# Kernel optimization log

Hardware: AMD Instinct MI355X
Metric: run time of the kernel (lower is better)

The kernel has to match this reference:

```python
"""Four-layer conditioned hybrid decoder trunk.

Even layers: one combined input projection whose columns are split between a
Griffin recurrent block (width-4 causal depthwise conv + RG-LRU, GeLU gate
branch) and an xLSTM mLSTM matrix-memory block (chunkwise-parallel,
exponential input gate, sigmoid forget gate, running-max stabiliser). The two
head-group outputs are concatenated and mapped back by one output projection.
Odd layers: stick-breaking attention (no softmax, no positional encoding,
strictly causal), swept in 128-query blocks over the causal key prefix.
Every token mixer is followed by a SwiGLU FFN. Every sub-layer is pre-RMSNorm
with adaLN shift/scale/gate from the per-sequence conditioning vector c.

Inputs:  x (BATCH, SEQ, D_MODEL) float32, c (BATCH, D_MODEL) float32, weights.
Output:  (BATCH, SEQ, D_MODEL).
"""
import jax, jax.numpy as jnp
from jax import lax
import numpy as np

D_MODEL = 2048
BATCH = 2
SEQ = 4096
DEPTH = 4

MIX_WIDTH = D_MODEL
EPS = 1e-6
LRU_WIDTH = MIX_WIDTH // 2
LRU_BLOCKS = 8
LRU_BLOCK_W = LRU_WIDTH // LRU_BLOCKS
CONV_W = 4
LRU_C = 8.0
MLSTM_WIDTH = MIX_WIDTH // 2
MLSTM_HEADS = 4
MLSTM_DV = MLSTM_WIDTH // MLSTM_HEADS
MLSTM_DK = MLSTM_DV // 2
MLSTM_QK = MLSTM_HEADS * MLSTM_DK
MLSTM_CHUNK = 128
AB_IN = 2 * LRU_WIDTH + 2 * MLSTM_QK + 2 * MLSTM_WIDTH + 2 * MLSTM_HEADS
SB_HEADS = 16
SB_HEAD_DIM = MIX_WIDTH // SB_HEADS
SB_BLOCK = 128
FFN_HIDDEN = ((8 * D_MODEL // 3 + 255) // 256) * 256


def rmsnorm(x, g):
    xf = x.astype(jnp.float32)
    y = xf * lax.rsqrt(jnp.mean(xf * xf, axis=-1, keepdims=True) + EPS)
    return (y * g.astype(jnp.float32)).astype(x.dtype)


def causal_depthwise_conv(x, w, b):
    C = x.shape[-1]
    y = lax.conv_general_dilated(x, w[:, None, :], window_strides=(1,), padding=[(CONV_W - 1, 0)],
                                 dimension_numbers=("NWC", "WIO", "NWC"), feature_group_count=C)
    return y + b


def _linear_recurrence_combine(e1, e2):
    a1, b1 = e1
    a2, b2 = e2
    return a1 * a2, a2 * b1 + b2


def rglru(x, gate_w, gate_b, lam):
    B, S, _ = x.shape
    xb = x.reshape(B, S, LRU_BLOCKS, LRU_BLOCK_W)
    g = jnp.einsum("bsnd,gnde->gbsne", xb, gate_w).reshape(2, B, S, LRU_WIDTH) + gate_b[:, None, None, :]
    r = jax.nn.sigmoid(g[0])
    i = jax.nn.sigmoid(g[1])
    log_a = LRU_C * r * jax.nn.log_sigmoid(lam)
    a = jnp.exp(log_a)
    u = jnp.sqrt(-jnp.expm1(2.0 * log_a)) * (i * x)
    _, h = lax.associative_scan(_linear_recurrence_combine, (a, u), axis=1)
    return h


def mlstm_chunkwise(q, k, v, ig, fg):
    B, S, H, _ = q.shape
    L = MLSTM_CHUNK
    NC = S // L

    def chunks(t):
        t = t.reshape((B, NC, L, H) + t.shape[3:])
        return jnp.moveaxis(jnp.moveaxis(t, 1, 0), 3, 2)

    qc = chunks(q)
    kc = chunks(k * (MLSTM_DK ** -0.5))
    vc = chunks(v)
    lic = chunks(ig)
    lfc = chunks(jax.nn.log_sigmoid(fg))
    causal = jnp.tril(jnp.ones((L, L), dtype=bool))

    def step(carry, xs):
        C, n, m = carry
        qb, kb, vb, li, lf = xs
        bcum = jnp.cumsum(lf, axis=-1)
        Dm = jnp.where(causal, bcum[..., :, None] - bcum[..., None, :] + li[..., None, :], -jnp.inf)
        m_inter = bcum + m[..., None]
        m_t = jnp.maximum(m_inter, jnp.max(Dm, axis=-1))
        w_intra = jnp.exp(Dm - m_t[..., None])
        w_inter = jnp.exp(m_inter - m_t)
        s = jnp.einsum("bhtd,bhsd->bhts", qb, kb) * w_intra
        num = jnp.einsum("bhts,bhsv->bhtv", s, vb) + w_inter[..., None] * jnp.einsum("bhvd,bhtd->bhtv", C, qb)
        den = jnp.sum(s, axis=-1) + w_inter * jnp.einsum("bhd,bhtd->bht", n, qb)
        h = num / jnp.maximum(jnp.abs(den), jnp.exp(-m_t))[..., None]
        b_last = bcum[..., -1]
        gk = b_last[..., None] - bcum + li
        m_new = jnp.maximum(b_last + m, jnp.max(gk, axis=-1))
        decay = jnp.exp(b_last + m - m_new)
        wk = jnp.exp(gk - m_new[..., None])
        C_new = decay[..., None, None] * C + jnp.einsum("bhs,bhsv,bhsd->bhvd", wk, vb, kb)
        n_new = decay[..., None] * n + jnp.einsum("bhs,bhsd->bhd", wk, kb)
        return (C_new, n_new, m_new), h

    init = (jnp.zeros((B, H, MLSTM_DV, MLSTM_DK), jnp.float32),
            jnp.zeros((B, H, MLSTM_DK), jnp.float32),
            jnp.zeros((B, H), jnp.float32))
    _, hs = lax.scan(step, init, (qc, kc, vc, lic, lfc))
    return jnp.transpose(hs, (1, 0, 3, 2, 4)).reshape(B, S, H, MLSTM_DV)


def rglru_mlstm_mixer(h, w_in, w_out, conv_w, conv_b, gate_w, gate_b, lam, m_gate_b, m_norm_g):
    B, S, _ = h.shape
    f32 = jnp.float32
    proj = (h @ w_in).astype(f32)
    cuts = np.cumsum([LRU_WIDTH, LRU_WIDTH, MLSTM_QK, MLSTM_QK, MLSTM_WIDTH, MLSTM_WIDTH, MLSTM_HEADS])
    xa, ya, q, k, v, o, ig, fg = jnp.split(proj, cuts, axis=-1)
    xa = causal_depthwise_conv(xa, conv_w.astype(f32), conv_b.astype(f32))
    out_a = rglru(xa, gate_w.astype(f32), gate_b.astype(f32), lam.astype(f32)) * jax.nn.gelu(ya)
    mgb = m_gate_b.astype(f32)
    hb = mlstm_chunkwise(q.reshape(B, S, MLSTM_HEADS, MLSTM_DK), k.reshape(B, S, MLSTM_HEADS, MLSTM_DK),
                         v.reshape(B, S, MLSTM_HEADS, MLSTM_DV), ig + mgb[0], fg + mgb[1])
    hb = hb * lax.rsqrt(jnp.mean(hb * hb, axis=-1, keepdims=True) + EPS)
    hb = hb * m_norm_g.astype(f32).reshape(MLSTM_HEADS, MLSTM_DV)
    out_b = hb.reshape(B, S, MLSTM_WIDTH) * jax.nn.sigmoid(o)
    mix = jnp.concatenate([out_a, out_b], axis=-1).astype(h.dtype)
    return mix @ w_out


def _stick_breaking_block(qb, kp, vp, start):
    z = jnp.einsum("bhtd,bhsd->bhts", qb, kp) * (SB_HEAD_DIM ** -0.5)
    t_idx = start + jnp.arange(qb.shape[2])
    s_idx = jnp.arange(kp.shape[2])
    mask = s_idx[None, :] < t_idx[:, None]
    log_omb = jnp.where(mask, -jax.nn.softplus(z), 0.0)
    rev = lax.cumsum(log_omb, axis=3, reverse=True)
    log_A = jax.nn.log_sigmoid(z) + (rev - log_omb)
    A = jnp.where(mask, jnp.exp(log_A), 0.0)
    return jnp.einsum("bhts,bhsd->bhtd", A, vp)


def stick_breaking_mixer(h, w_qkv, w_out):
    B, S, _ = h.shape
    qkv = (h @ w_qkv).astype(jnp.float32).reshape(B, S, 3, SB_HEADS, SB_HEAD_DIM)
    qkv = jnp.transpose(qkv, (2, 0, 3, 1, 4))
    q, k, v = qkv[0], qkv[1], qkv[2]
    outs = []
    for start in range(0, S, SB_BLOCK):
        end = start + SB_BLOCK
        outs.append(_stick_breaking_block(q[:, :, start:end], k[:, :, :end], v[:, :, :end], start))
    o = jnp.concatenate(outs, axis=2)
    o = jnp.transpose(o, (0, 2, 1, 3)).reshape(B, S, SB_HEADS * SB_HEAD_DIM).astype(h.dtype)
    return o @ w_out


def swiglu(h, w1, w3, w2):
    return (jax.nn.silu(h @ w1) * (h @ w3)) @ w2


def setup_inputs(seed: int = 0) -> dict:
    key = jax.random.key(seed)
    ks = jax.random.split(key, 24)
    f32 = jnp.float32
    ne, no = (DEPTH + 1) // 2, DEPTH // 2

    def nrm(k, shape, scale):
        return jax.random.normal(k, shape, f32) * scale

    u = jax.random.uniform(ks[13], (ne, LRU_WIDTH), f32, 0.9, 0.999)
    mlstm_gate_b = jnp.stack([nrm(ks[14], (ne, MLSTM_HEADS), 0.1),
                              jax.random.uniform(ks[15], (ne, MLSTM_HEADS), f32, 3.0, 6.0)], axis=1)
    return {
        "x": nrm(ks[0], (BATCH, SEQ, D_MODEL), 1.0),
        "c": nrm(ks[1], (BATCH, D_MODEL), 1.0),
        "ada_w": nrm(ks[2], (DEPTH, 2, D_MODEL, 3 * D_MODEL), 0.5 * D_MODEL ** -0.5),
        "ada_b": nrm(ks[3], (DEPTH, 2, 3 * D_MODEL), 0.02),
        "norm_g": 1.0 + nrm(ks[4], (DEPTH, 2, D_MODEL), 0.02),
        "final_g": 1.0 + nrm(ks[5], (D_MODEL,), 0.02),
        "ffn_w1": nrm(ks[6], (DEPTH, D_MODEL, FFN_HIDDEN), D_MODEL ** -0.5),
        "ffn_w3": nrm(ks[7], (DEPTH, D_MODEL, FFN_HIDDEN), D_MODEL ** -0.5),
        "ffn_w2": nrm(ks[8], (DEPTH, FFN_HIDDEN, D_MODEL), FFN_HIDDEN ** -0.5),
        "ab_w_in": nrm(ks[9], (ne, D_MODEL, AB_IN), D_MODEL ** -0.5),
        "ab_w_out": nrm(ks[10], (ne, MIX_WIDTH, D_MODEL), MIX_WIDTH ** -0.5),
        "lru_conv_w": nrm(ks[11], (ne, CONV_W, LRU_WIDTH), CONV_W ** -0.5),
        "lru_conv_b": nrm(ks[12], (ne, LRU_WIDTH), 0.02),
        "lru_gate_w": nrm(ks[16], (ne, 2, LRU_BLOCKS, LRU_BLOCK_W, LRU_BLOCK_W), LRU_BLOCK_W ** -0.5),
        "lru_gate_b": nrm(ks[17], (ne, 2, LRU_WIDTH), 0.02),
        "lru_lambda": jnp.log(u) - jnp.log1p(-u),
        "mlstm_gate_b": mlstm_gate_b,
        "mlstm_norm_g": 1.0 + nrm(ks[18], (ne, MLSTM_WIDTH), 0.02),
        "sb_w_qkv": nrm(ks[19], (no, D_MODEL, 3 * SB_HEADS * SB_HEAD_DIM), D_MODEL ** -0.5),
        "sb_w_out": nrm(ks[20], (no, SB_HEADS * SB_HEAD_DIM, D_MODEL), (SB_HEADS * SB_HEAD_DIM) ** -0.5),
    }


def reference(x, c, ada_w, ada_b, norm_g, final_g, ffn_w1, ffn_w3, ffn_w2,
              ab_w_in, ab_w_out, lru_conv_w, lru_conv_b, lru_gate_w, lru_gate_b, lru_lambda,
              mlstm_gate_b, mlstm_norm_g, sb_w_qkv, sb_w_out):
    c_act = jax.nn.silu(c)
    for layer in range(DEPTH):
        j = layer // 2
        shift, scale, gate = jnp.split(c_act @ ada_w[layer, 0] + ada_b[layer, 0], 3, axis=-1)
        hn = rmsnorm(x, norm_g[layer, 0]) * (1.0 + scale[:, None, :]) + shift[:, None, :]
        if layer % 2 == 0:
            y = rglru_mlstm_mixer(hn, ab_w_in[j], ab_w_out[j], lru_conv_w[j], lru_conv_b[j],
                                  lru_gate_w[j], lru_gate_b[j], lru_lambda[j],
                                  mlstm_gate_b[j], mlstm_norm_g[j])
        else:
            y = stick_breaking_mixer(hn, sb_w_qkv[j], sb_w_out[j])
        x = x + gate[:, None, :] * y
        shift, scale, gate = jnp.split(c_act @ ada_w[layer, 1] + ada_b[layer, 1], 3, axis=-1)
        hn = rmsnorm(x, norm_g[layer, 1]) * (1.0 + scale[:, None, :]) + shift[:, None, :]
        x = x + gate[:, None, :] * swiglu(hn, ffn_w1[layer], ffn_w3[layer], ffn_w2[layer])
    return rmsnorm(x, final_g)
```

## Files before the change

kernel.hip:

```cpp
#include <hip/hip_runtime.h>
#include <cstdio>
#include <cstdint>

#ifndef CONV_KA_V
#define CONV_KA_V 2
#define CONV_KB_V 2
#endif
constexpr int NWAVES = 8;
constexpr int BATCH = 2, SEQ = 4096, DM = 2048, DEPTH = 4, M = BATCH * SEQ;
constexpr int LRU_W = 1024, NBLK = 8, BW = 128;
constexpr int MLW = 1024, MH = 4, DV = 256, DK = 128, MQK = 512, CH = 128, NCH = SEQ / CH;
constexpr int AB_IN = 5128, AB_IN_PAD = 5376;
constexpr int SBH = 16, SBD = 128;
constexpr int FF = 5632;
constexpr float EPS = 1e-6f;
constexpr float LOG2E = 1.4426950408889634f, LN2 = 0.6931471805599453f;

constexpr size_t MiB = 1u << 20;
constexpr size_t WS_CTL = 0, CTL_ZERO_BYTES = 1 * MiB;
constexpr size_t WS_MOD = 1 * MiB;
constexpr size_t WS_WABIN = 2 * MiB;
constexpr size_t WS_WABOUT = 44 * MiB;
constexpr size_t WS_WQKV = 60 * MiB;
constexpr size_t WS_WSBO = 108 * MiB;
constexpr size_t WS_W13 = 124 * MiB;
constexpr size_t WS_W2 = 300 * MiB;
constexpr size_t WS_HN = 388 * MiB;
constexpr size_t WS_P0 = 420 * MiB;
constexpr size_t WS_IG = 516 * MiB;
constexpr size_t WS_MIX = 517 * MiB;
constexpr size_t WS_ACT = 549 * MiB;
constexpr size_t WS_DC = 637 * MiB;
constexpr size_t WS_CIN = 669 * MiB;
constexpr size_t WS_SMALL = 685 * MiB;
constexpr size_t WS_HLOC = 686 * MiB;
constexpr size_t WS_PCUM = 718 * MiB;
constexpr size_t WS_AGG = 750 * MiB;
constexpr size_t WS_HTMP = 752 * MiB;
constexpr size_t WS_WGT = 784 * MiB;
constexpr size_t WS_CARRY = 785 * MiB;
constexpr size_t WS_END = 786 * MiB;
constexpr int CW_BAR = 4096;

constexpr int BIG_BYTES = 147456;
constexpr int MISC_OFF = BIG_BYTES;
constexpr int SM_OFF = BIG_BYTES + 1024;
constexpr int LDS_BYTES = 163840;

namespace pg8 {
#define PG8_LAS __attribute__((address_space(3)))
typedef unsigned short bf16_t;
typedef short bf16x8 __attribute__((ext_vector_type(8)));
typedef float f32x4 __attribute__((ext_vector_type(4)));
typedef unsigned u32x4 __attribute__((ext_vector_type(4)));
constexpr int BM = 256, BK = 64, HALF = 128, HTB = HALF * BK * 2  , STAGE_BYTES = 8 * HTB, NXCD = 8, WGM = 8;

__host__ __device__ __forceinline__ int lds_byte(int r, int c) { const int st = (r >> 4) * 2 + (c >> 5), rr = r & 15, cc = c & 31, ob = rr * 64 + cc * 2; return st * 1024 + (ob ^ (((ob >> 9) & 1) << 5)); }
__host__ __device__ __forceinline__ void stage_rc(int b, int& R, int& C) { const int st = b / 1024, sb = b % 1024, swz = sb ^ (((sb >> 9) & 1) << 5); R = (st >> 1) * 16 + swz / 64; C = (st & 1) * 32 + (swz % 64) / 2; }
__host__ __device__ __forceinline__ int perm32(int rho) { const int n = rho >> 4, i = rho & 15; return 8 * (i >> 2) + 4 * n + (i & 3); }

struct Unit { int pm, pn; };
struct Gemm { const bf16_t* A; const bf16_t* Bt; int M, N, K; };

struct StaticOrder {
    int nM, nN, nwg, G, c;
    __host__ __device__ void init(int M, int N, int G_, int c_) { nM = M / BM; nN = N / BM; nwg = nM * nN; G = G_; c = c_; }
    __host__ __device__ bool next(int i, Unit& u) const {
        const long L = (long)i * G + c; if (L >= nwg) return false;
        int wgid = (int)L; { const int q = nwg / NXCD, r = nwg % NXCD, xcd = wgid % NXCD, off = wgid / NXCD; wgid = (xcd < r ? xcd * (q + 1) : r * (q + 1) + (xcd - r) * q) + off; }
        const int nig = WGM * nN, gid = wgid / nig, fm = gid * WGM, gsz = (nM - fm) < WGM ? (nM - fm) : WGM;
        u.pm = fm + ((wgid % nig) % gsz); u.pn = (wgid % nig) / gsz; return true;
    }
    __device__ __forceinline__ void a_ready(const Unit&) const {}
    __device__ __forceinline__ void done(const Unit&) const {}
};

__device__ __forceinline__ unsigned cvt_pk_bf16(float lo, float hi) { unsigned r; asm volatile("v_cvt_pk_bf16_f32 %0, %1, %2" : "=v"(r) : "v"(lo), "v"(hi)); return r; }
typedef float f32x2 __attribute__((ext_vector_type(2)));
__device__ __forceinline__ u32x4 pack8(f32x4 v0, f32x4 v1) { u32x4 w; w.x = cvt_pk_bf16(v0[0], v0[1]); w.y = cvt_pk_bf16(v0[2], v0[3]); w.z = cvt_pk_bf16(v1[0], v1[1]); w.w = cvt_pk_bf16(v1[2], v1[3]); return w; }

struct EpiBf16Split {
    static constexpr bool PERM = true, AFTER_DRAIN = false;
    bf16_t* O; int ldc; int split_cols; size_t split_stride; float scale0;
    __device__ __forceinline__ void operator()(const f32x4 (&acc)[2][2][4][2], const Unit& u, int wr, int wc, int fr, int fq) const {
        const int row0 = u.pm * BM + wr * 64 + fr; int colt = u.pn * BM; bf16_t* base = O;
        float sc = 1.f; { const int t = colt / split_cols; base += (size_t)t * split_stride; colt -= t * split_cols; if (t == 0) sc = scale0; }
        const int col0 = colt + wc * 32 + 8 * fq;
#pragma unroll
        for (int ai = 0; ai < 2; ++ai)
#pragma unroll
            for (int m = 0; m < 4; ++m) { bf16_t* rowp = base + (size_t)(row0 + ai * HALF + m * 16) * ldc + col0;
#pragma unroll
                for (int bj = 0; bj < 2; ++bj) { *(u32x4*)(rowp + bj * HALF) = pack8(acc[ai][bj][m][0] * sc, acc[ai][bj][m][1] * sc); } }
    }
};

struct EpiResid {
    static constexpr bool PERM = true, AFTER_DRAIN = false;
    const float* base; float* out; const float* gate0;
    __device__ __forceinline__ void operator()(const f32x4 (&acc)[2][2][4][2], const Unit& u, int wr, int wc, int fr, int fq) const {
        const int row0 = u.pm * BM + wr * 64 + fr, col0 = u.pn * BM + wc * 32 + 8 * fq;
        const float* gp = gate0 + (u.pm >= 16 ? 6144 : 0) + col0;
        f32x4 gv[2][2];
#pragma unroll
        for (int bj = 0; bj < 2; ++bj)
#pragma unroll
            for (int n = 0; n < 2; ++n) gv[bj][n] = *(const f32x4*)(gp + bj * HALF + 4 * n);
#pragma unroll
        for (int ai = 0; ai < 2; ++ai)
#pragma unroll
            for (int m = 0; m < 4; ++m) { const size_t off = (size_t)(row0 + ai * HALF + m * 16) * 2048 + col0;
#pragma unroll
                for (int bj = 0; bj < 2; ++bj)
#pragma unroll
                    for (int n = 0; n < 2; ++n) { const f32x4 b = *(const f32x4*)(base + off + bj * HALF + 4 * n); *(f32x4*)(out + off + bj * HALF + 4 * n) = b + gv[bj][n] * acc[ai][bj][m][n]; }
                if (m & 1) asm volatile("" ::: "memory"); }
    }
};

struct EpiSwiGLU {
    static constexpr bool PERM = true, AFTER_DRAIN = false;
    bf16_t* O;
    static __device__ __forceinline__ f32x4 silu_mul(f32x4 a, f32x4 b) { f32x4 r;
#pragma unroll
        for (int i = 0; i < 4; ++i) { const float e = __builtin_amdgcn_exp2f(-a[i] * 1.4426950408889634f); r[i] = a[i] * __builtin_amdgcn_rcpf(1.f + e) * b[i]; }
        return r; }
    __device__ __forceinline__ void operator()(const f32x4 (&acc)[2][2][4][2], const Unit& u, int wr, int wc, int fr, int fq) const {
        const int row0 = u.pm * BM + wr * 64 + fr, col0 = u.pn * HALF + wc * 32 + 8 * fq;
#pragma unroll
        for (int ai = 0; ai < 2; ++ai)
#pragma unroll
            for (int m = 0; m < 4; ++m) { bf16_t* rowp = O + (size_t)(row0 + ai * HALF + m * 16) * 5632 + col0;
                *(u32x4*)rowp = pack8(silu_mul(acc[ai][0][m][0], acc[ai][1][m][0]), silu_mul(acc[ai][0][m][1], acc[ai][1][m][1])); }
    }
};

struct EpiInProj {
    static constexpr bool PERM = true, AFTER_DRAIN = false;
    float* XA; bf16_t *YA, *Qm, *Km, *Vm, *Om; float *IG, *FG; float kscale;
    __device__ __forceinline__ void operator()(const f32x4 (&acc)[2][2][4][2], const Unit& u, int wr, int wc, int fr, int fq) const {
        const int pn = u.pn, row0 = u.pm * BM + wr * 64 + fr, cl = wc * 32 + 8 * fq;
        if (pn < 4) {
#pragma unroll
            for (int ai = 0; ai < 2; ++ai)
#pragma unroll
                for (int m = 0; m < 4; ++m) { float* rp = XA + (size_t)(row0 + ai * HALF + m * 16) * 1024 + pn * 256 + cl;
#pragma unroll
                    for (int bj = 0; bj < 2; ++bj)
#pragma unroll
                        for (int n = 0; n < 2; ++n) *(f32x4*)(rp + bj * HALF + 4 * n) = acc[ai][bj][m][n]; }
        } else if (pn < 20) {
            bf16_t* base; int ld, colt; float sc = 1.f;
// ... 390 lines not shown
__device__ __forceinline__ void mx3_rglru_unit(const MixP& P, int tid, int b, int c, int half) {
    const int chn = half * 512 + tid;
    float carry = 0.f;
    for (int c2 = 0; c2 < c; ++c2) carry = P.AGGP[(b * NCH + c2) * LRU_W + chn] * carry + P.AGGH[(b * NCH + c2) * LRU_W + chn];
    for (int tt = 0; tt < CH; ++tt) { const size_t row = (size_t)b * SEQ + c * CH + tt; const float h = P.HLOC[row * LRU_W + chn] + P.PCUM[row * LRU_W + chn] * carry;
        const float y = bf2f(P.YA[row * LRU_W + chn]); P.MIX[row * DM + chn] = f2bf(h * gelu_tanh(y)); }
}

__device__ __forceinline__ void mx1_mlstm_unit(const MixP& P, LAS unsigned char* lds, int tid, int b, int h, int c) {
    LAS bf16* VS = (LAS bf16*)lds;
    LAS float* KS = (LAS float*)(lds + 65536);
    LAS float* sm = (LAS float*)(lds + SM_OFF); LAS float *s_li = sm, *s_lf = sm + 128, *s_bc = sm + 256, *s_g = sm + 384, *s_sc = sm + 768;
    const size_t rowbase = (size_t)b * SEQ + c * CH; const int uidx = (b * MH + h) * NCH + c;
    if (tid < 128) { s_li[tid] = P.IG[(rowbase + tid) * 4 + h] + P.mgb[h]; s_lf[tid] = logsigmoidf_(P.FG[(rowbase + tid) * 4 + h] + P.mgb[MH + h]); }
    __syncthreads();
    if (tid == 0) { float acc = 0.f, G = -INFINITY; for (int s = 0; s < 128; ++s) { acc += s_lf[s]; s_bc[s] = acc; const float g = s_li[s] - acc; s_g[s] = g; G = fmaxf(G, g); } s_sc[0] = G; s_sc[1] = acc; }
    __syncthreads();
    { const float G = s_sc[0]; const int s = tid >> 2, q = tid & 3; const float w = __expf(s_g[s] - G);
      const bf16* vp = P.Vm + (rowbase + s) * MLW + h * DV;
#pragma unroll
      for (int i = 0; i < 8; ++i) { const int ch = q + 4 * i; *(LAS v4u*)(VS + s * 256 + ch * 8) = *(const GAS v4u*)(vp + ch * 8); }
      const bf16* kp = P.Km + (rowbase + s) * MQK + h * DK + q * 32;
#pragma unroll
      for (int i = 0; i < 4; ++i) { const v4u kk = *(const GAS v4u*)(kp + i * 8); LAS float* d = KS + s * 128 + q * 32 + i * 8;
          d[0] = w * bflo(kk.x); d[1] = w * bfhi(kk.x); d[2] = w * bflo(kk.y); d[3] = w * bfhi(kk.y); d[4] = w * bflo(kk.z); d[5] = w * bfhi(kk.z); d[6] = w * bflo(kk.w); d[7] = w * bfhi(kk.w); } }
    __syncthreads();
    { const int d = tid & 127, vg = tid >> 7;
      float* dc = P.DC + ((size_t)uidx * DV + vg * 64) * DK + d;
#pragma unroll 1
      for (int i = 0; i < 64; ++i) { const LAS bf16* vcol = VS + vg * 64 + i; float acc = 0.f;
#pragma unroll 8
          for (int s = 0; s < 128; ++s) acc += KS[s * 128 + d] * bf2f(vcol[s * 256]);
          dc[(size_t)i * DK] = acc; }
      if (tid < 128) { float a = 0.f; for (int s = 0; s < 128; ++s) a += KS[s * 128 + tid]; P.DN[uidx * DK + tid] = a; }
      if (tid == 0) { P.MLOC[uidx] = s_sc[1] + s_sc[0]; P.BLAST[uidx] = s_sc[1]; } }
    __syncthreads();
}

__device__ __forceinline__ void mx2_mlstm(const MixP& P, LAS unsigned char* lds, int tid, int gtid, int NT) {
    LAS float* sm = (LAS float*)(lds + SM_OFF); LAS float *s_dec = sm, *s_scl = sm + 256, *s_min = sm + 512;
    if (tid < 8) { float m = 0.f; for (int k = 0; k < NCH; ++k) { const int u = tid * NCH + k; s_min[u] = m; const float bl = P.BLAST[u], ml = P.MLOC[u]; const float mn = fmaxf(bl + m, ml);
        s_dec[u] = __expf(bl + m - mn); s_scl[u] = __expf(ml - mn); m = mn; } }
    __syncthreads();
    typedef float f32x2v __attribute__((ext_vector_type(2)));
    for (int e2 = gtid; e2 < 8 * DV * DK / 2; e2 += NT) { const int chain = e2 / (DV * DK / 2), idx = (e2 % (DV * DK / 2)) * 2;
        const float* dcp = P.DC + (size_t)chain * NCH * (DV * DK) + idx; bf16* cip = P.CIN + (size_t)chain * NCH * (DV * DK) + idx;
        f32x2v d[NCH];
#pragma unroll
        for (int k = 0; k < NCH; ++k) d[k] = *(const GAS f32x2v*)(dcp + (size_t)k * (DV * DK));
        float c0 = 0.f, c1 = 0.f;
#pragma unroll
        for (int k = 0; k < NCH; ++k) { const int u = chain * NCH + k; *(GAS unsigned*)(cip + (size_t)k * (DV * DK)) = pk2(c0, c1); const float dd = s_dec[u], sc = s_scl[u]; c0 = dd * c0 + sc * d[k].x; c1 = dd * c1 + sc * d[k].y; } }
    if (gtid < 8 * DK) { const int chain = gtid / DK, dd_ = gtid % DK; float nv = 0.f; float dn[NCH];
#pragma unroll
        for (int k = 0; k < NCH; ++k) dn[k] = P.DN[(chain * NCH + k) * DK + dd_];
#pragma unroll
        for (int k = 0; k < NCH; ++k) { const int u = chain * NCH + k; P.NIN[u * DK + dd_] = nv; nv = s_dec[u] * nv + s_scl[u] * dn[k]; } }
    if (gtid < 256) P.MIN[gtid] = s_min[gtid];
    __syncthreads();
}

__device__ __forceinline__ void mx3_mlstm_unit(const MixP& P, LAS unsigned char* lds, int tid, int lane, int wave, int b, int h, int c) {
    constexpr int SS = 129, KSTR = 130;
    LAS float* S = (LAS float*)lds;
    LAS bf16* QS = (LAS bf16*)(lds + 66048);
    LAS bf16* KSb = (LAS bf16*)(lds + 66048 + 32768);
    LAS float* sm = (LAS float*)(lds + SM_OFF); LAS float *s_li = sm, *s_lf = sm + 128, *s_bc = sm + 256, *s_g = sm + 384, *s_M = sm + 512, *s_dn = sm + 640, *s_wi = sm + 768, *s_nin = sm + 896;
    const size_t rowbase = (size_t)b * SEQ + c * CH; const int uidx = (b * MH + h) * NCH + c;
    const float m_in = P.MIN[uidx];
    if (tid < 128) { s_li[tid] = P.IG[(rowbase + tid) * 4 + h] + P.mgb[h]; s_lf[tid] = logsigmoidf_(P.FG[(rowbase + tid) * 4 + h] + P.mgb[MH + h]); s_nin[tid] = P.NIN[uidx * DK + tid]; }
    { const int s = tid >> 2, q = tid & 3;
      const bf16* qp = P.Qm + (rowbase + s) * MQK + h * DK + q * 32; const bf16* kp = P.Km + (rowbase + s) * MQK + h * DK + q * 32;
#pragma unroll
      for (int i = 0; i < 4; ++i) { *(LAS v4u*)(QS + s * 128 + q * 32 + i * 8) = *(const GAS v4u*)(qp + i * 8);
          const v4u kk = *(const GAS v4u*)(kp + i * 8); LAS unsigned* kd = (LAS unsigned*)(KSb + s * KSTR + q * 32 + i * 8); kd[0] = kk.x; kd[1] = kk.y; kd[2] = kk.z; kd[3] = kk.w; } }
    __syncthreads();
    if (tid == 0) { float acc = 0.f, cm = m_in; for (int s = 0; s < 128; ++s) { acc += s_lf[s]; s_bc[s] = acc; const float g = s_li[s] - acc; s_g[s] = g; cm = fmaxf(cm, g); s_M[s] = cm; s_wi[s] = __expf(m_in - cm); } }
    __syncthreads();
    { const int s = tid & 127, tg = tid >> 7;
      const float gs = s_g[s]; const LAS unsigned* krow = (const LAS unsigned*)(KSb + s * KSTR);
#pragma unroll 1
      for (int i = 0; i < 32; ++i) { const int t = tg * 32 + i; float acc = 0.f; const LAS unsigned* qrow = (const LAS unsigned*)(QS + t * 128);
#pragma unroll 8
          for (int d2 = 0; d2 < 64; ++d2) { const unsigned qp = qrow[d2], kp = krow[d2]; acc += bflo(qp) * bflo(kp) + bfhi(qp) * bfhi(kp); }
          S[t * SS + s] = (s <= t) ? acc * __expf(gs - s_M[t]) : 0.f; } }
    __syncthreads();
    if (tid < 128) { const int t = tid; float den = 0.f; for (int s = 0; s < 128; ++s) den += S[t * SS + s];
        float qn = 0.f; for (int d = 0; d < 128; ++d) qn += bf2f(QS[t * 128 + d]) * s_nin[d];
        den += s_wi[t] * qn; const float mt = s_bc[t] + s_M[t]; s_dn[t] = 1.f / fmaxf(fabsf(den), __expf(-mt)); }
    __syncthreads();
    { const int v = tid & 255, tg = tid >> 8;
      const bf16* cp = P.CIN + ((size_t)uidx * DV + v) * DK;
      const bf16* vp = P.Vm + rowbase * MLW + h * DV + v;
      float* ht = P.HTMP + (size_t)uidx * CH * DV;
#pragma unroll 1
      for (int i = 0; i < 64; ++i) { const int t = tg * 64 + i; float acc = 0.f; const LAS unsigned* qrow = (const LAS unsigned*)(QS + t * 128);
#pragma unroll 4
          for (int d2 = 0; d2 < 64; ++d2) { const unsigned qp = qrow[d2]; const unsigned cc = *(const GAS unsigned*)(cp + 2 * d2); acc += bflo(qp) * bflo(cc) + bfhi(qp) * bfhi(cc); }
          acc *= s_wi[t];
          const LAS float* srow = S + t * SS;
#pragma unroll 4
          for (int s = 0; s < 128; ++s) acc += srow[s] * bf2f(*(const GAS bf16*)(vp + (size_t)s * MLW));
          ht[t * DV + v] = acc * s_dn[t]; } }
    __syncthreads();
    const float* HS = P.HTMP + (size_t)uidx * CH * DV;
    for (int i = 0; i < 16; ++i) { const int t = wave * 16 + i; const f32x4 hv = *(const GAS f32x4*)(HS + t * 256 + 4 * lane);
        const float ss = wave_sum((hv.x * hv.x + hv.y * hv.y) + (hv.z * hv.z + hv.w * hv.w)); const float rstd = 1.f / sqrtf(ss * (1.f / DV) + EPS);
        const f32x4 ng = *(const GAS f32x4*)(P.mng + h * DV + 4 * lane); const v2u ob = *(const GAS v2u*)(P.Om + (rowbase + t) * MLW + h * DV + 4 * lane);
        const float o0 = sigmoidf_(bflo(ob.x)), o1 = sigmoidf_(bfhi(ob.x)), o2 = sigmoidf_(bflo(ob.y)), o3 = sigmoidf_(bfhi(ob.y));
        v2u w; w.x = pk2(hv.x * rstd * ng.x * o0, hv.y * rstd * ng.y * o1); w.y = pk2(hv.z * rstd * ng.z * o2, hv.w * rstd * ng.w * o3);
        *(GAS v2u*)(P.MIX + (rowbase + t) * DM + LRU_W + h * DV + 4 * lane) = w; }
    __syncthreads();
}

__device__ __forceinline__ void attn_v1_phase(const bf16* Q, const bf16* K, const bf16* V, bf16* O, LAS unsigned char* lds, int lane, int wave, int gw, int NGW) {
    LAS float* qs = (LAS float*)(lds + wave * 512);
    for (int u = gw; u < BATCH * SBH * SEQ; u += NGW) {
        const int bh = u & 31, t = u >> 5, b = bh >> 4, h = bh & 15;
        const size_t rowbase = (size_t)b * SEQ;
        { const unsigned qp = *(const GAS unsigned*)(Q + (rowbase + t) * DM + h * SBD + 2 * lane); qs[2 * lane] = bflo(qp); qs[2 * lane + 1] = bfhi(qp); }
        LDS_WAIT();
        float o0 = 0.f, o1 = 0.f, carry = 0.f;
        for (int kb = (t - 1) >> 6; kb >= 0 && t > 0; --kb) {
            const int s = kb * 64 + lane; const bool valid = s < t;
            const bf16* kp = K + (rowbase + s) * DM + h * SBD;
            float z = 0.f;
#pragma unroll
            for (int i = 0; i < 16; ++i) { const v4u kk = *(const GAS v4u*)(kp + i * 8); const LAS float* qq = qs + i * 8;
                z += qq[0] * bflo(kk.x) + qq[1] * bfhi(kk.x) + qq[2] * bflo(kk.y) + qq[3] * bfhi(kk.y) + qq[4] * bflo(kk.z) + qq[5] * bfhi(kk.z) + qq[6] * bflo(kk.w) + qq[7] * bfhi(kk.w); }
            const float sp = valid ? (fmaxf(z, 0.f) + __builtin_amdgcn_logf(1.f + __builtin_amdgcn_exp2f(-fabsf(z)))) : 0.f;
            float x = sp;
#pragma unroll
            for (int off = 1; off < 64; off <<= 1) { const float y = __shfl_down(x, off); if (lane + off < 64) x += y; }
            const float R = x + carry; carry += __shfl(x, 0);
            const float A = valid ? __builtin_amdgcn_exp2f(z - R) : 0.f;
            const bf16* vp = V + (rowbase + kb * 64) * DM + h * SBD + 2 * lane;
            for (int l = 0; l < 64; ++l) { const float a = __shfl(A, l); const unsigned pr = *(const GAS unsigned*)(vp + (size_t)l * DM); o0 += a * bflo(pr); o1 += a * bfhi(pr); }
        }
        *(GAS unsigned*)(O + (rowbase + t) * DM + h * SBD + 2 * lane) = pk2(o0, o1);
    }
}

namespace sba {
typedef float f32x16 __attribute__((ext_vector_type(16)));
typedef short v4i16_t __attribute__((ext_vector_type(4)));
typedef float f32x2_t __attribute__((ext_vector_type(2))); typedef __bf16 bf16x2_t __attribute__((ext_vector_type(2)));
__device__ __forceinline__ unsigned cvtpk_s(float lo, float hi) { f32x2_t v = {lo, hi}; bf16x2_t b = __builtin_convertvector(v, bf16x2_t); return __builtin_bit_cast(unsigned, b); }
__device__ __forceinline__ int img_off(int row, int ch) { return 256 * row + 16 * (ch ^ (((row & 3) << 2) | ((row >> 2) & 3))); }
__device__ __forceinline__ v4i16_t vtr(const LAS unsigned char* p) { return __builtin_amdgcn_ds_read_tr16_b64_v4i16((LAS v4i16_t*)p); }

__device__ __forceinline__ void sb_weights(f32x16& p, float& carry, int hi) {
    float w[16];
#pragma unroll
    for (int r = 0; r < 16; ++r) { const float e = __builtin_amdgcn_exp2f(__builtin_fminf(p[r], 100.f)); p[r] = e; w[r] = __builtin_amdgcn_rcpf(1.f + e); }
    float E[4], Od[4];
#pragma unroll
    for (int m = 0; m < 4; ++m) { w[4 * m + 2] *= w[4 * m + 3]; w[4 * m + 1] *= w[4 * m + 2]; w[4 * m] *= w[4 * m + 1];
        const unsigned tv = __float_as_uint(w[4 * m]); auto rr = __builtin_amdgcn_permlane32_swap(tv, tv, false, false); E[m] = __uint_as_float(rr[0]); Od[m] = __uint_as_float(rr[1]); }
    float SP[4]; SP[3] = carry; SP[2] = SP[3] * (E[3] * Od[3]); SP[1] = SP[2] * (E[2] * Od[2]); SP[0] = SP[1] * (E[1] * Od[1]); carry = SP[0] * (E[0] * Od[0]);
#pragma unroll
    for (int m = 0; m < 4; ++m) { const float off = hi ? SP[m] : SP[m] * Od[m];
#pragma unroll
        for (int i = 0; i < 4; ++i) { const int r = 4 * m + i; p[r] = (p[r] * off) * w[r]; } }
}
__device__ __forceinline__ void sb_mask(f32x16& p, int lim  ) {
#pragma unroll
    for (int r = 0; r < 16; ++r) p[r] = ((r & 3) + 8 * (r >> 2) < lim) ? p[r] : -INFINITY;
}

__device__ __forceinline__ void attn_unit(const bf16* Q, const bf16* K, const bf16* V, bf16* O, LAS unsigned char* lds, int tid, int b, int h, int qb) {
    const int lane = tid & 63, wave = __builtin_amdgcn_readfirstlane(tid >> 6), r32 = lane & 31, hi = lane >> 5;
    const size_t rowbase = (size_t)b * SEQ; const int q0 = qb * 256, Qw = q0 + 32 * wave, t = Qw + r32;
    bf16x8 qf[8];
    { const bf16* qp = Q + (rowbase + t) * DM + h * SBD + hi * 8;
#pragma unroll
      for (int d = 0; d < 8; ++d) qf[d] = *(const GAS bf16x8*)(qp + d * 16); }
    f32x16 o[4];
#pragma unroll
    for (int i = 0; i < 4; ++i)
#pragma unroll
        for (int r = 0; r < 16; ++r) o[i][r] = 0.f;
    float carry = 1.f;
    const int NT = 4 * qb + 4;
    const int sr = tid >> 4, sc = tid & 15;
    const GAS unsigned char* kg = (const GAS unsigned char*)(K + rowbase * DM + h * SBD); const GAS unsigned char* vg = (const GAS unsigned char*)(V + rowbase * DM + h * SBD);
    const unsigned goff = (unsigned)(sr * DM + sc * 8) * 2u;
    const int w0 = img_off(sr, sc), w1 = img_off(sr + 32, sc);
    v4u sk0, sk1, sv0, sv1;
#define SB_LOAD(kt) do { const unsigned o_ = goff + (unsigned)(kt) * (64u * DM * 2u); sk0 = *(const GAS v4u*)(kg + o_); sk1 = *(const GAS v4u*)(kg + o_ + 32u * DM * 2u); sv0 = *(const GAS v4u*)(vg + o_); sv1 = *(const GAS v4u*)(vg + o_ + 32u * DM * 2u); } while (0)
#define SB_WRITE(buf) do { LAS unsigned char* kb_ = lds + (buf) * 16384; LAS unsigned char* vb_ = lds + 32768 + (buf) * 16384; *(LAS v4u*)(kb_ + w0) = sk0; *(LAS v4u*)(kb_ + w1) = sk1; *(LAS v4u*)(vb_ + w0) = sv0; *(LAS v4u*)(vb_ + w1) = sv1; } while (0)
    const int krt = ((r32 & 3) << 2) | ((r32 >> 2) & 3);
    const int i16 = lane & 15, q4 = i16 >> 2, p4 = i16 & 3, gb = (lane >> 4) & 1;
    const int vlow0 = ((2 * gb + (p4 >> 1)) ^ hi), vlow1 = vlow0 ^ 2;
    const int vrow0 = 256 * (4 * hi + q4) + 8 * (p4 & 1);
    SB_LOAD(NT - 1); SB_WRITE(0); __syncthreads();
    for (int it = 0; it < NT; ++it) {
        const int kt = NT - 1 - it, buf = it & 1, key0 = kt * 64;
        if (it + 1 < NT) SB_LOAD(kt - 1);
        const bool skip = key0 >= Qw + 31, full = key0 + 63 < Qw;
        if (!skip) {
            const LAS unsigned char* Kb = lds + buf * 16384; const LAS unsigned char* Vb = lds + 32768 + buf * 16384;
            f32x16 p0, p1;
#pragma unroll
            for (int r = 0; r < 16; ++r) { p0[r] = 0.f; p1[r] = 0.f; }
#pragma unroll
            for (int d = 0; d < 8; ++d) { const int off = 256 * r32 + 16 * ((2 * d + hi) ^ krt);
                const bf16x8 k0 = *(const LAS bf16x8*)(Kb + off), k1 = *(const LAS bf16x8*)(Kb + off + 8192);
                p0 = __builtin_amdgcn_mfma_f32_32x32x16_bf16(k0, qf[d], p0, 0, 0, 0); p1 = __builtin_amdgcn_mfma_f32_32x32x16_bf16(k1, qf[d], p1, 0, 0, 0); }
            bf16x8 af[2][2];
#define SB_PACK(P, u) do { _Pragma("unroll") for (int s = 0; s < 2; ++s) { v4u aw; aw.x = cvtpk_s(P[8 * s], P[8 * s + 1]); aw.y = cvtpk_s(P[8 * s + 2], P[8 * s + 3]); aw.z = cvtpk_s(P[8 * s + 4], P[8 * s + 5]); aw.w = cvtpk_s(P[8 * s + 6], P[8 * s + 7]); af[u][s] = __builtin_bit_cast(bf16x8, aw); } } while (0)
            if (!full) { sb_mask(p1, t - key0 - 32 - 4 * hi); sb_mask(p0, t - key0 - 4 * hi); }
            sb_weights(p1, carry, hi); SB_PACK(p1, 1); __builtin_amdgcn_sched_barrier(0); sb_weights(p0, carry, hi); SB_PACK(p0, 0);
#undef SB_PACK
            __builtin_amdgcn_sched_barrier(0);
#pragma unroll
            for (int u = 0; u < 2; ++u)
#pragma unroll
                for (int s = 0; s < 2; ++s) {
#pragma unroll
                    for (int db = 0; db < 4; ++db) {
                        const int c0 = (((db ^ q4) << 2) | vlow0), c1 = (((db ^ q4) << 2) | vlow1);
                        const v4i16_t lo = vtr(Vb + vrow0 + 256 * (32 * u + 16 * s) + 16 * c0), hh = vtr(Vb + vrow0 + 256 * (32 * u + 16 * s + 8) + 16 * c1);
                        const bf16x8 vf = {lo[0], lo[1], lo[2], lo[3], hh[0], hh[1], hh[2], hh[3]};
                        o[db] = __builtin_amdgcn_mfma_f32_32x32x16_bf16(vf, af[u][s], o[db], 0, 0, 0);
                    }
                }
        }
        if (it + 1 < NT) SB_WRITE(buf ^ 1);
        __syncthreads();
    }
#undef SB_LOAD
#undef SB_WRITE
    bf16* op = O + (rowbase + t) * DM + h * SBD + 4 * hi;
#pragma unroll
    for (int db = 0; db < 4; ++db)
#pragma unroll
        for (int g = 0; g < 4; ++g) { v2u w; w.x = cvtpk_s(o[db][4 * g], o[db][4 * g + 1]); w.y = cvtpk_s(o[db][4 * g + 2], o[db][4 * g + 3]); *(GAS v2u*)(op + 32 * db + 8 * g) = w; }
}

__device__ __forceinline__ void attn_phase(const bf16* Q, const bf16* K, const bf16* V, bf16* O, LAS unsigned char* lds, int tid, int vcu, int G) {
    for (int pi = vcu; pi < 256; pi += G) {
        const int bh = pi >> 3, x = pi & 7;
#pragma unroll 1
        for (int uu = 0; uu < 2; ++uu) attn_unit(Q, K, V, O, lds, tid, bh >> 4, bh & 15, uu ? x : 15 - x);
    }
}
}

namespace mls {
using sba::f32x16; using sba::v4i16_t; using sba::cvtpk_s; using sba::img_off; using sba::vtr;
__device__ __forceinline__ float half_sum(float x) { const unsigned u = __float_as_uint(x); auto rr = __builtin_amdgcn_permlane32_swap(u, u, false, false); return __uint_as_float(rr[0]) + __uint_as_float(rr[1]); }

__device__ __forceinline__ void stage_v(const bf16* Vm, size_t rowbase, int h, LAS unsigned char* lds, int tid) {
    const int c32 = tid & 31; const bf16* vp = Vm + rowbase * MLW + h * DV + c32 * 8;
#pragma unroll
    for (int k = 0; k < 8; ++k) { const int row = (tid >> 5) + 16 * k; const v4u x = *(const GAS v4u*)(vp + (size_t)row * MLW); *(LAS v4u*)(lds + (c32 >> 4) * 32768 + img_off(row, c32 & 15)) = x; }
}
__device__ __forceinline__ void gate_scan(const MixP& P, size_t rowbase, int h, int lane, float& bc0, float& bc1, float& g0, float& g1) {
    const float li0 = P.IG[(rowbase + 2 * lane) * 4 + h] + P.mgb[h], li1 = P.IG[(rowbase + 2 * lane + 1) * 4 + h] + P.mgb[h];
    const float lf0 = logsigmoidf_(P.FG[(rowbase + 2 * lane) * 4 + h] + P.mgb[MH + h]), lf1 = logsigmoidf_(P.FG[(rowbase + 2 * lane + 1) * 4 + h] + P.mgb[MH + h]);
    const float ps = lf0 + lf1; float x = ps;
#pragma unroll
    for (int off = 1; off < 64; off <<= 1) { const float y = lane_up(x, off, lane); if (lane >= off) x += y; }
    bc0 = (x - ps) + lf0; bc1 = bc0 + lf1; g0 = li0 - bc0; g1 = li1 - bc1;
}

__device__ __forceinline__ void mx1_unit(const MixP& P, LAS unsigned char* lds, int tid, int b, int h, int c) {
    const int lane = tid & 63, wave = __builtin_amdgcn_readfirstlane(tid >> 6), r32 = lane & 31, hi = lane >> 5;
    LAS float* sm = (LAS float*)(lds + SM_OFF); LAS float *s_w = sm, *s_sc = sm + 128;
    const size_t rowbase = (size_t)b * SEQ + c * CH; const int uidx = (b * MH + h) * NCH + c;
    stage_v(P.Vm, rowbase, h, lds, tid);
    if (wave == 0) { float bc0, bc1, g0, g1; gate_scan(P, rowbase, h, lane, bc0, bc1, g0, g1);
        const float G = wave_max(fmaxf(g0, g1));
        s_w[2 * lane] = __expf(g0 - G); s_w[2 * lane + 1] = __expf(g1 - G);
        const float bl = __int_as_float(__builtin_amdgcn_readlane(__float_as_int(bc1), 63)); if (lane == 0) { s_sc[0] = G; s_sc[1] = bl; } }
    __syncthreads();
    { const int row = tid >> 2, q = tid & 3; const float w = s_w[row]; const bf16* kp = P.Km + (rowbase + row) * MQK + h * DK + q * 32;
#pragma unroll
      for (int i = 0; i < 4; ++i) { const v4u kk = *(const GAS v4u*)(kp + i * 8); v4u o;
          o.x = cvtpk_s(w * bflo(kk.x), w * bfhi(kk.x)); o.y = cvtpk_s(w * bflo(kk.y), w * bfhi(kk.y)); o.z = cvtpk_s(w * bflo(kk.z), w * bfhi(kk.z)); o.w = cvtpk_s(w * bflo(kk.w), w * bfhi(kk.w));
          *(LAS v4u*)(lds + 65536 + img_off(row, 4 * q + i)) = o; } }
    __syncthreads();
    f32x16 acc[4], accn[4];
#pragma unroll
    for (int i = 0; i < 4; ++i)
#pragma unroll
        for (int r = 0; r < 16; ++r) { acc[i][r] = 0.f; accn[i][r] = 0.f; }
    const int i16 = lane & 15, q4 = i16 >> 2, p4 = i16 & 3, gb = (lane >> 4) & 1;
    const int lowb = 2 * gb + (p4 >> 1);
    const int rowb = 256 * (8 * hi + q4) + 8 * (p4 & 1);
    const LAS unsigned char* Vb = lds + (wave >> 2) * 32768; const LAS unsigned char* Kb = lds + 65536;
    const int vdb = wave & 3;
    const bf16x8 ones = {0x3F80, 0x3F80, 0x3F80, 0x3F80, 0x3F80, 0x3F80, 0x3F80, 0x3F80};
#pragma unroll
    for (int ks = 0; ks < 8; ++ks) {
        const int lw0 = lowb ^ (2 * hi), lw1 = lowb ^ (2 * hi + 1);
        const v4i16_t vl = vtr(Vb + rowb + 256 * (16 * ks) + 16 * (((vdb ^ q4) << 2) | lw0)), vh2 = vtr(Vb + rowb + 256 * (16 * ks + 4) + 16 * (((vdb ^ q4) << 2) | lw1));
        const bf16x8 vf = {vl[0], vl[1], vl[2], vl[3], vh2[0], vh2[1], vh2[2], vh2[3]};
#pragma unroll
        for (int db = 0; db < 4; ++db) {
            const v4i16_t kl = vtr(Kb + rowb + 256 * (16 * ks) + 16 * (((db ^ q4) << 2) | lw0)), kh = vtr(Kb + rowb + 256 * (16 * ks + 4) + 16 * (((db ^ q4) << 2) | lw1));
            const bf16x8 kf = {kl[0], kl[1], kl[2], kl[3], kh[0], kh[1], kh[2], kh[3]};
            acc[db] = __builtin_amdgcn_mfma_f32_32x32x16_bf16(vf, kf, acc[db], 0, 0, 0);
            if (wave == 0) accn[db] = __builtin_amdgcn_mfma_f32_32x32x16_bf16(ones, kf, accn[db], 0, 0, 0);
        }
    }
    float* dc = P.DC + ((size_t)uidx * DV + 32 * wave) * DK + r32;
#pragma unroll
    for (int db = 0; db < 4; ++db)
#pragma unroll
        for (int r = 0; r < 16; ++r) dc[(size_t)((r & 3) + 8 * (r >> 2) + 4 * hi) * DK + 32 * db] = acc[db][r];
    if (wave == 0 && hi == 0) {
#pragma unroll
        for (int db = 0; db < 4; ++db) P.DN[uidx * DK + 32 * db + r32] = accn[db][0]; }
    if (tid == 0) { P.MLOC[uidx] = s_sc[1] + s_sc[0]; P.BLAST[uidx] = s_sc[1]; }
    __syncthreads();
}

__device__ __forceinline__ void mx3_unit(const MixP& P, LAS unsigned char* lds, int tid, int b, int h, int c) {
    const int lane = tid & 63, wave = __builtin_amdgcn_readfirstlane(tid >> 6), r32 = lane & 31, hi = lane >> 5;
    const int qb = wave & 3, vh = wave >> 2;
    LAS float* sm = (LAS float*)(lds + SM_OFF); LAS float *s_g2 = sm, *s_M2 = sm + 128, *s_bc = sm + 256, *s_nin = sm + 384, *s_part = sm + 512;
    const size_t rowbase = (size_t)b * SEQ + c * CH; const int uidx = (b * MH + h) * NCH + c;
    const float m_in = P.MIN[uidx];
    stage_v(P.Vm, rowbase, h, lds, tid);
    if (wave == 0) { float bc0, bc1, g0, g1; gate_scan(P, rowbase, h, lane, bc0, bc1, g0, g1);
        float y = fmaxf(g0, g1);
#pragma unroll
        for (int off = 1; off < 64; off <<= 1) { const float z = lane_up(y, off, lane); if (lane >= off) y = fmaxf(y, z); }
        float ex = lane_up(y, 1, lane); if (lane == 0) ex = -INFINITY;
        const float M0 = fmaxf(m_in, fmaxf(ex, g0)), M1 = fmaxf(m_in, y);
        s_g2[2 * lane] = g0 * LOG2E; s_g2[2 * lane + 1] = g1 * LOG2E; s_M2[2 * lane] = M0 * LOG2E; s_M2[2 * lane + 1] = M1 * LOG2E; s_bc[2 * lane] = bc0; s_bc[2 * lane + 1] = bc1; }
    if (wave == 1) { s_nin[lane] = P.NIN[uidx * DK + lane]; s_nin[64 + lane] = P.NIN[uidx * DK + 64 + lane]; }
    const int t = 32 * qb + r32;
    bf16x8 qf[8];
    { const bf16* qp = P.Qm + (rowbase + t) * MQK + h * DK + hi * 8;
#pragma unroll
      for (int d = 0; d < 8; ++d) qf[d] = *(const GAS bf16x8*)(qp + d * 16); }
    __syncthreads();
    const float M2 = s_M2[t], bct = s_bc[t];
    const float wint = __builtin_amdgcn_exp2f(m_in * LOG2E - M2);
    f32x16 acc[4];
#pragma unroll
    for (int i = 0; i < 4; ++i)
#pragma unroll
        for (int r = 0; r < 16; ++r) acc[i][r] = 0.f;
    { const bf16* cp = P.CIN + ((size_t)uidx * DV + 128 * vh + r32) * DK + hi * 8;
#pragma unroll
      for (int vb = 0; vb < 4; ++vb)
#pragma unroll
          for (int d = 0; d < 8; ++d) { const bf16x8 cf = *(const GAS bf16x8*)(cp + (size_t)(32 * vb) * DK + d * 16); acc[vb] = __builtin_amdgcn_mfma_f32_32x32x16_bf16(cf, qf[d], acc[vb], 0, 0, 0); } }
#pragma unroll
    for (int i = 0; i < 4; ++i)
#pragma unroll
        for (int r = 0; r < 16; ++r) acc[i][r] *= wint;
    float qn = 0.f;
#pragma unroll
    for (int d = 0; d < 8; ++d)
#pragma unroll
        for (int j = 0; j < 8; ++j) qn += bf2f((bf16)qf[d][j]) * s_nin[16 * d + 8 * hi + j];
    float den = wint * half_sum(qn), dpart = 0.f;
    const int i16 = lane & 15, q4 = i16 >> 2, p4 = i16 & 3, gb = (lane >> 4) & 1;
    const int vlow0 = ((2 * gb + (p4 >> 1)) ^ hi), vlow1 = vlow0 ^ 2;
    const int vrow0 = 256 * (4 * hi + q4) + 8 * (p4 & 1);
    const LAS unsigned char* Vb = lds + vh * 32768;
    for (int kb = 0; kb <= qb; ++kb) {
        f32x16 p;
#pragma unroll
        for (int r = 0; r < 16; ++r) p[r] = 0.f;
        { const bf16* kp = P.Km + (rowbase + 32 * kb + r32) * MQK + h * DK + hi * 8;
#pragma unroll
          for (int d = 0; d < 8; ++d) { const bf16x8 kf = *(const GAS bf16x8*)(kp + d * 16); p = __builtin_amdgcn_mfma_f32_32x32x16_bf16(kf, qf[d], p, 0, 0, 0); } }
#pragma unroll
        for (int m = 0; m < 4; ++m) { const f32x4 gq = *(const LAS f32x4*)(s_g2 + 32 * kb + 8 * m + 4 * hi);
#pragma unroll
            for (int i = 0; i < 4; ++i) { const int r = 4 * m + i; float w = __builtin_amdgcn_exp2f(gq[i] - M2); if (kb == qb) w = (8 * m + 4 * hi + i <= r32) ? w : 0.f; p[r] *= w; dpart += p[r]; } }
        bf16x8 af[2];
#pragma unroll
        for (int s = 0; s < 2; ++s) { v4u aw; aw.x = cvtpk_s(p[8 * s], p[8 * s + 1]); aw.y = cvtpk_s(p[8 * s + 2], p[8 * s + 3]); aw.z = cvtpk_s(p[8 * s + 4], p[8 * s + 5]); aw.w = cvtpk_s(p[8 * s + 6], p[8 * s + 7]); af[s] = __builtin_bit_cast(bf16x8, aw); }
        const LAS unsigned char* Vk = Vb + 256 * 32 * kb;
#pragma unroll
        for (int s = 0; s < 2; ++s)
#pragma unroll
// ... 255 lines not shown
```

Before: 4.215 ms.

## Stagger attention waves and deepen K/V prefetch with triple-buffered V

Restructures the stick-breaking attention inner loop. Half the waves (wave >= 4) defer their P·V MFMA to the next iteration so their matrix work overlaps the other waves' exp/rcp weight computation. V now uses a triple LDS buffer so the lagged waves can still read the previous tile. Global K/V loads are issued two tiles ahead through alternating register sets, and s_setprio raises priority around the MFMA sections. The clamp before exp2 is also written as inline v_min_f32 assembly. The cost is more registers and LDS, plus added scheduling complexity.

New measurement: 4.178 ms. Within noise of the previous version (-0.9%).

```diff
diff --git a/kernel.hip b/kernel.hip
--- a/kernel.hip
+++ b/kernel.hip
@@ -1,3 +1,4 @@
+#define REPMASK 0
 #include <hip/hip_runtime.h>
 #include <cstdio>
 #include <cstdint>
@@ -694,7 +695,7 @@
 __device__ __forceinline__ void sb_weights(f32x16& p, float& carry, int hi) {
     float w[16];
 #pragma unroll
-    for (int r = 0; r < 16; ++r) { const float e = __builtin_amdgcn_exp2f(__builtin_fminf(p[r], 100.f)); p[r] = e; w[r] = __builtin_amdgcn_rcpf(1.f + e); }
+    for (int r = 0; r < 16; ++r) { float zc; asm("v_min_f32_e32 %0, 0x42c80000, %1" : "=v"(zc) : "v"(p[r])); const float e = __builtin_amdgcn_exp2f(zc); p[r] = e; w[r] = __builtin_amdgcn_rcpf(1.f + e); }
     float E[4], Od[4];
 #pragma unroll
     for (int m = 0; m < 4; ++m) { w[4 * m + 2] *= w[4 * m + 3]; w[4 * m + 1] *= w[4 * m + 2]; w[4 * m] *= w[4 * m + 1];
@@ -735,42 +736,51 @@
     const int i16 = lane & 15, q4 = i16 >> 2, p4 = i16 & 3, gb = (lane >> 4) & 1;
     const int vlow0 = ((2 * gb + (p4 >> 1)) ^ hi), vlow1 = vlow0 ^ 2;
     const int vrow0 = 256 * (4 * hi + q4) + 8 * (p4 & 1);
-    SB_LOAD(NT - 1); SB_WRITE(0); __syncthreads();
-    for (int it = 0; it < NT; ++it) {
-        const int kt = NT - 1 - it, buf = it & 1, key0 = kt * 64;
-        if (it + 1 < NT) SB_LOAD(kt - 1);
-        const bool skip = key0 >= Qw + 31, full = key0 + 63 < Qw;
-        if (!skip) {
-            const LAS unsigned char* Kb = lds + buf * 16384; const LAS unsigned char* Vb = lds + 32768 + buf * 16384;
-            f32x16 p0, p1;
-#pragma unroll
-            for (int r = 0; r < 16; ++r) { p0[r] = 0.f; p1[r] = 0.f; }
-#pragma unroll
-            for (int d = 0; d < 8; ++d) { const int off = 256 * r32 + 16 * ((2 * d + hi) ^ krt);
-                const bf16x8 k0 = *(const LAS bf16x8*)(Kb + off), k1 = *(const LAS bf16x8*)(Kb + off + 8192);
-                p0 = __builtin_amdgcn_mfma_f32_32x32x16_bf16(k0, qf[d], p0, 0, 0, 0); p1 = __builtin_amdgcn_mfma_f32_32x32x16_bf16(k1, qf[d], p1, 0, 0, 0); }
-            bf16x8 af[2][2];
+    const bool lag = wave >= 4;
+    bf16x8 af[2][2]; bool have = false; int pvb = 0, vb = 0;
+#define SB_AV(VBUF) do { const LAS unsigned char* Vb_ = lds + 32768 + (VBUF) * 16384; __builtin_amdgcn_s_setprio(1); \
+        _Pragma("unroll") for (int u = 0; u < 2; ++u) _Pragma("unroll") for (int s = 0; s < 2; ++s) _Pragma("unroll") for (int db = 0; db < 4; ++db) { \
+            const int c0 = (((db ^ q4) << 2) | vlow0), c1 = (((db ^ q4) << 2) | vlow1); \
+            const v4i16_t lo = vtr(Vb_ + vrow0 + 256 * (32 * u + 16 * s) + 16 * c0), hh = vtr(Vb_ + vrow0 + 256 * (32 * u + 16 * s + 8) + 16 * c1); \
+            const bf16x8 vf = {lo[0], lo[1], lo[2], lo[3], hh[0], hh[1], hh[2], hh[3]}; \
+            o[db] = __builtin_amdgcn_mfma_f32_32x32x16_bf16(vf, af[u][s], o[db], 0, 0, 0); } __builtin_amdgcn_s_setprio(0); } while (0)
+#define SB_WRITE3(kbuf, vbuf) do { LAS unsigned char* kb_ = lds + (kbuf) * 16384; LAS unsigned char* vb_ = lds + 32768 + (vbuf) * 16384; *(LAS v4u*)(kb_ + w0) = sk0; *(LAS v4u*)(kb_ + w1) = sk1; *(LAS v4u*)(vb_ + w0) = sv0; *(LAS v4u*)(vb_ + w1) = sv1; } while (0)
+#define SB_LOADS(S, kt) do { const unsigned o_ = goff + (unsigned)(kt) * (64u * DM * 2u); S##k0 = *(const GAS v4u*)(kg + o_); S##k1 = *(const GAS v4u*)(kg + o_ + 32u * DM * 2u); S##v0 = *(const GAS v4u*)(vg + o_); S##v1 = *(const GAS v4u*)(vg + o_ + 32u * DM * 2u); } while (0)
+#define SB_WRITES(S, kbuf, vbuf) do { LAS unsigned char* kb_ = lds + (kbuf) * 16384; LAS unsigned char* vb_ = lds + 32768 + (vbuf) * 16384; *(LAS v4u*)(kb_ + w0) = S##k0; *(LAS v4u*)(kb_ + w1) = S##k1; *(LAS v4u*)(vb_ + w0) = S##v0; *(LAS v4u*)(vb_ + w1) = S##v1; } while (0)
 #define SB_PACK(P, u) do { _Pragma("unroll") for (int s = 0; s < 2; ++s) { v4u aw; aw.x = cvtpk_s(P[8 * s], P[8 * s + 1]); aw.y = cvtpk_s(P[8 * s + 2], P[8 * s + 3]); aw.z = cvtpk_s(P[8 * s + 4], P[8 * s + 5]); aw.w = cvtpk_s(P[8 * s + 6], P[8 * s + 7]); af[u][s] = __builtin_bit_cast(bf16x8, aw); } } while (0)
-            if (!full) { sb_mask(p1, t - key0 - 32 - 4 * hi); sb_mask(p0, t - key0 - 4 * hi); }
-            sb_weights(p1, carry, hi); SB_PACK(p1, 1); __builtin_amdgcn_sched_barrier(0); sb_weights(p0, carry, hi); SB_PACK(p0, 0);
+#define SB_STEP(S, it) do { \
+        const int kt = NT - 1 - (it), buf = (it) & 1, key0 = kt * 64; \
+        const bool skip = key0 >= Qw + 31, full = key0 + 63 < Qw; \
+        if (lag && have) { SB_AV(pvb); __builtin_amdgcn_sched_barrier(0); } \
+        have = false; \
+        if (!skip) { \
+            const LAS unsigned char* Kb = lds + buf * 16384; \
+            f32x16 p0, p1; \
+            _Pragma("unroll") for (int r = 0; r < 16; ++r) { p0[r] = 0.f; p1[r] = 0.f; } __builtin_amdgcn_s_setprio(1); \
+            _Pragma("unroll") for (int d = 0; d < 8; ++d) { const int off = 256 * r32 + 16 * ((2 * d + hi) ^ krt); \
+                const bf16x8 k0 = *(const LAS bf16x8*)(Kb + off), k1 = *(const LAS bf16x8*)(Kb + off + 8192); \
+                p0 = __builtin_amdgcn_mfma_f32_32x32x16_bf16(k0, qf[d], p0, 0, 0, 0); p1 = __builtin_amdgcn_mfma_f32_32x32x16_bf16(k1, qf[d], p1, 0, 0, 0); } __builtin_amdgcn_s_setprio(0); \
+            if (!full) { sb_mask(p1, t - key0 - 32 - 4 * hi); sb_mask(p0, t - key0 - 4 * hi); } \
+            sb_weights(p1, carry, hi); SB_PACK(p1, 1); __builtin_amdgcn_sched_barrier(0); sb_weights(p0, carry, hi); SB_PACK(p0, 0); \
+            __builtin_amdgcn_sched_barrier(0); \
+            have = true; \
+            if (!lag) { SB_AV(vb); have = false; } \
+        } \
+        pvb = vb; vb = (vb == 2) ? 0 : vb + 1; \
+        if ((it) + 1 < NT) SB_WRITES(S, buf ^ 1, vb); \
+        if ((it) + 3 < NT) SB_LOADS(S, kt - 3); \
+        __syncthreads(); } while (0)
+    v4u sAk0, sAk1, sAv0, sAv1, sBk0, sBk1, sBv0, sBv1;
+    SB_LOADS(sA, NT - 1); SB_WRITES(sA, 0, 0); SB_LOADS(sA, NT - 2); SB_LOADS(sB, NT - 3); __syncthreads();
+    for (int it = 0; it < NT; it += 2) { SB_STEP(sA, it); SB_STEP(sB, it + 1); }
+#undef SB_STEP
 #undef SB_PACK
-            __builtin_amdgcn_sched_barrier(0);
-#pragma unroll
-            for (int u = 0; u < 2; ++u)
-#pragma unroll
-                for (int s = 0; s < 2; ++s) {
-#pragma unroll
-                    for (int db = 0; db < 4; ++db) {
-                        const int c0 = (((db ^ q4) << 2) | vlow0), c1 = (((db ^ q4) << 2) | vlow1);
-                        const v4i16_t lo = vtr(Vb + vrow0 + 256 * (32 * u + 16 * s) + 16 * c0), hh = vtr(Vb + vrow0 + 256 * (32 * u + 16 * s + 8) + 16 * c1);
-                        const bf16x8 vf = {lo[0], lo[1], lo[2], lo[3], hh[0], hh[1], hh[2], hh[3]};
-                        o[db] = __builtin_amdgcn_mfma_f32_32x32x16_bf16(vf, af[u][s], o[db], 0, 0, 0);
-                    }
-                }
-        }
-        if (it + 1 < NT) SB_WRITE(buf ^ 1);
-        __syncthreads();
-    }
+#undef SB_LOADS
+#undef SB_WRITES
+    if (lag && have) SB_AV(pvb);
+    __syncthreads();
+#undef SB_AV
+#undef SB_WRITE3
 #undef SB_LOAD
 #undef SB_WRITE
     bf16* op = O + (rowbase + t) * DM + h * SBD + 4 * hi;
```
